# Performance work log

Hardware: AMD Instinct MI355X
Metric: run time of the kernel (lower is better)

Reference implementation:

```python
import math
import jax
import jax.numpy as jnp
from jax import lax
import numpy as np

D_MODEL = 1024
BATCH = 4
SEQ = 4096
DEPTH = 4

GRID_W = 64
CTX_LEN = 256
EPS = 1e-6
N_BRANCH = 3
BRANCH_W = D_MODEL // 2
N_MOD = 9
D_FF = ((8 * D_MODEL // 3 + 255) // 256) * 256
CONV_W = 4
CONV_LEFT = 2
ML_HEADS = 4
ML_DV = BRANCH_W // ML_HEADS
ML_DK = ML_DV // 2
ML_QK = ML_HEADS * ML_DK
ML_V = BRANCH_W
ML_CHUNK = 64
LRU_WIDTH = BRANCH_W
LRU_BLOCKS = 8
LRU_BLOCK = LRU_WIDTH // LRU_BLOCKS
LRU_C = 8.0
DN_HEADS = 4
DN_DV = BRANCH_W // DN_HEADS
DN_DK = DN_DV
DN_K = DN_HEADS * DN_DK
DN_V = BRANCH_W
DN_CHUNK = 64
IN_WIDTHS = (ML_QK, ML_QK, ML_V, ML_V, 4 * ML_HEADS,
             LRU_WIDTH, LRU_WIDTH,
             DN_K, DN_K, DN_V, DN_V, 4 * DN_HEADS,
             N_BRANCH * D_MODEL)
D_IN = sum(IN_WIDTHS)


def rmsnorm(x, g):
    x32 = x.astype(jnp.float32)
    y = x32 * lax.rsqrt(jnp.mean(x32 * x32, axis=-1, keepdims=True) + EPS)
    return (y * g.astype(jnp.float32)).astype(x.dtype)


def l2norm(x):
    x32 = x.astype(jnp.float32)
    return (x32 * lax.rsqrt(jnp.sum(x32 * x32, axis=-1, keepdims=True) + EPS)).astype(x.dtype)


def modulate(x, g, shift, scale):
    return rmsnorm(x, g) * (1 + scale) + shift


def centred_conv(x, w):
    L = x.shape[1]
    xp = jnp.pad(x, ((0, 0), (CONV_LEFT, CONV_W - 1 - CONV_LEFT), (0, 0)))
    return sum(xp[:, j:j + L] * w[j] for j in range(CONV_W))


def to_chunks(a, T):
    B, L = a.shape[:2]
    return jnp.moveaxis(a.reshape((B, L // T, T) + a.shape[2:]), 1, 0)


def from_chunks(a):
    nc, B, T = a.shape[:3]
    return jnp.moveaxis(a, 0, 1).reshape((B, nc * T) + a.shape[3:])


def to_colmajor(a):
    B, S = a.shape[:2]
    rows = S // GRID_W
    a = a.reshape((B, rows, GRID_W) + a.shape[2:])
    return jnp.swapaxes(a, 1, 2).reshape((B, S) + a.shape[3:])


def from_colmajor(a):
    B, S = a.shape[:2]
    rows = S // GRID_W
    a = a.reshape((B, GRID_W, rows) + a.shape[2:])
    return jnp.swapaxes(a, 1, 2).reshape((B, S) + a.shape[3:])


def bidir_prefix(scan_fn, ctx_f, ctx_b, lat_f, lat_b, init):
    flip = lambda t: tuple(jnp.flip(a, axis=1) for a in t)
    st_f, yc_f = scan_fn(ctx_f, init)
    _, yl_f = scan_fn(lat_f, st_f)
    st_b, yc_b = scan_fn(flip(ctx_b), init)
    _, yl_b = scan_fn(flip(lat_b), st_b)
    return yc_f + jnp.flip(yc_b, axis=1), yl_f + jnp.flip(yl_b, axis=1)


def mlstm_scan(inp, state):
    dtype = inp[0].dtype
    q, k, v, ig, fg = (a.astype(jnp.float32) for a in inp)
    T = ML_CHUNK
    causal = jnp.tril(jnp.ones((T, T), dtype=bool))

    def step(carry, blk):
        C, n, m = carry
        qc, kc, vc, ic, fc = blk
        b = jnp.cumsum(jax.nn.log_sigmoid(fc), axis=1)
        logD = b[:, :, None, :] - b[:, None, :, :] + ic[:, None, :, :]
        logD = jnp.where(causal[None, :, :, None], logD, -jnp.inf)
        inter = b + m[:, None, :]
        m_t = jnp.maximum(inter, jnp.max(logD, axis=2))
        w_in = jnp.exp(inter - m_t)
        s = jnp.einsum('bthd,bshd->btsh', qc, kc) * jnp.exp(logD - m_t[:, :, None, :])
        num = jnp.einsum('btsh,bshv->bthv', s, vc) + w_in[..., None] * jnp.einsum('bthd,bhdv->bthv', qc, C)
        den = jnp.sum(s, axis=2) + w_in * jnp.einsum('bthd,bhd->bth', qc, n)
        h = num / jnp.maximum(jnp.abs(den), jnp.exp(-m_t))[..., None]
        bT = b[:, -1]
        log_ws = bT[:, None, :] - b + ic
        m_new = jnp.maximum(bT + m, jnp.max(log_ws, axis=1))
        ws = jnp.exp(log_ws - m_new[:, None, :])
        dec = jnp.exp(bT + m - m_new)
        C = dec[..., None, None] * C + jnp.einsum('bth,bthd,bthv->bhdv', ws, kc, vc)
        n = dec[..., None] * n + jnp.einsum('bth,bthd->bhd', ws, kc)
        return (C, n, m_new), h

    state, h = lax.scan(step, state, tuple(to_chunks(a, T) for a in (q, k, v, ig, fg)))
    return state, from_chunks(h).astype(dtype)


def _mlstm_prep(q, k, v, gt, gate_b):
    B, L, _ = q.shape
    q = q.reshape(B, L, ML_HEADS, ML_DK) * (ML_DK ** -0.5)
    k = k.reshape(B, L, ML_HEADS, ML_DK)
    v = v.reshape(B, L, ML_HEADS, ML_DV)
    gt = gt.reshape(B, L, 4, ML_HEADS) + gate_b
    return (q, k, v, gt[:, :, 0], gt[:, :, 2]), (q, k, v, gt[:, :, 1], gt[:, :, 3])


def _mlstm_out(h, o, norm_g):
    B, L = h.shape[:2]
    h = rmsnorm(h, norm_g.reshape(ML_HEADS, ML_DV)).reshape(B, L, ML_V)
    return h * jax.nn.sigmoid(o)


def mlstm_branch(pc, pl, gate_b, norm_g, with_ctx_out):
    fc, bc = _mlstm_prep(pc[0], pc[1], pc[2], pc[4], gate_b)
    fl, bl = _mlstm_prep(pl[0], pl[1], pl[2], pl[4], gate_b)
    B = pl[0].shape[0]
    init = (jnp.zeros((B, ML_HEADS, ML_DK, ML_DV), jnp.float32),
            jnp.zeros((B, ML_HEADS, ML_DK), jnp.float32),
            jnp.zeros((B, ML_HEADS), jnp.float32))
    hc, hl = bidir_prefix(mlstm_scan, fc, bc, fl, bl, init)
    yc = _mlstm_out(hc, pc[3], norm_g) if with_ctx_out else None
    return yc, _mlstm_out(hl, pl[3], norm_g)


def blockdiag(x, w):
    B, L, C = x.shape
    return jnp.einsum('blni,nij->blnj', x.reshape(B, L, LRU_BLOCKS, LRU_BLOCK), w).reshape(B, L, C)


def lru_scan(inp, h0):
    dtype = inp[1].dtype
    log_a, bx = (a.astype(jnp.float32) for a in inp)
    a = jnp.exp(log_a)
    bx = bx.at[:, 0].add(a[:, 0] * h0)
    comb = lambda l, r: (l[0] * r[0], r[0] * l[1] + r[1])
    _, h = lax.associative_scan(comb, (a, bx), axis=1)
    return h[:, -1], h.astype(dtype)


def _lru_prep(xb, conv_w, conv_b, w_a, b_a, w_x, b_x, lam):
    xc = centred_conv(xb, conv_w) + conv_b

    def direction(d):
        r = jax.nn.sigmoid(blockdiag(xc, w_a[d]) + b_a[d])
        i = jax.nn.sigmoid(blockdiag(xc, w_x[d]) + b_x[d])
        log_a = -LRU_C * jax.nn.softplus(-lam[d]) * r
        return (log_a, jnp.sqrt(-jnp.expm1(2 * log_a)) * (i * xc))

    return direction(0), direction(1)


def lru_branch(pc, pl, conv_w, conv_b, w_a, b_a, w_x, b_x, lam, with_ctx_out):
    fc, bc = _lru_prep(pc[0], conv_w, conv_b, w_a, b_a, w_x, b_x, lam)
    fl, bl = _lru_prep(pl[0], conv_w, conv_b, w_a, b_a, w_x, b_x, lam)
    init = jnp.zeros((pl[0].shape[0], LRU_WIDTH), jnp.float32)
    hc, hl = bidir_prefix(lru_scan, fc, bc, fl, bl, init)
    yc = hc * jax.nn.gelu(pc[1]) if with_ctx_out else None
    return yc, hl * jax.nn.gelu(pl[1])


def gdn_scan(inp, S0):
    dtype = inp[0].dtype
    q, k, v, g, beta = (a.astype(jnp.float32) for a in inp)
    T = DN_CHUNK
    incl = jnp.tril(jnp.ones((T, T), dtype=bool))
    strict = jnp.tril(jnp.ones((T, T), dtype=bool), -1)
    eye = jnp.eye(T, dtype=jnp.float32)

    def step(S, blk):
        qc, kc, vc, gc, bc = blk
        qc, kc, vc = (jnp.swapaxes(a, 1, 2) for a in (qc, kc, vc))
        gc, bc = jnp.swapaxes(gc, 1, 2), jnp.swapaxes(bc, 1, 2)
        G = jnp.cumsum(gc, axis=-1)
        diff = G[..., :, None] - G[..., None, :]
        gam = jnp.where(incl, jnp.exp(jnp.where(incl, diff, 0.0)), 0.0)
        A = jnp.where(strict, bc[..., :, None] * jnp.einsum('bhtd,bhsd->bhts', kc, kc) * gam, 0.0)
        rhs = jnp.concatenate([bc[..., None] * vc, bc[..., None] * kc * jnp.exp(G)[..., None]], axis=-1)
        sol = lax.linalg.triangular_solve(eye + A, rhs, left_side=True, lower=True, unit_diagonal=True)
        u, w = sol[..., :DN_DV], sol[..., DN_DV:]
        vnew = u - jnp.einsum('bhtk,bhkv->bhtv', w, S)
        o = (jnp.exp(G)[..., None] * jnp.einsum('bhtk,bhkv->bhtv', qc, S)
             + jnp.einsum('bhts,bhsv->bhtv', jnp.einsum('bhtk,bhsk->bhts', qc, kc) * gam, vnew))
        GT = G[..., -1]
        S = (jnp.exp(GT)[..., None, None] * S
             + jnp.einsum('bhs,bhsk,bhsv->bhkv', jnp.exp(GT[..., None] - G), kc, vnew))
        return S, jnp.swapaxes(o, 1, 2)

    S, o = lax.scan(step, S0, tuple(to_chunks(a, T) for a in (q, k, v, g, beta)))
    return S, from_chunks(o).astype(dtype)


def _gdn_prep(q, k, v, ba, conv_w, a_log, dt_bias):
    B, L, _ = q.shape
    qkv = jax.nn.silu(centred_conv(jnp.concatenate([q, k, v], axis=-1), conv_w))
    q, k, v = jnp.split(qkv, [DN_K, 2 * DN_K], axis=-1)
    q = l2norm(q.reshape(B, L, DN_HEADS, DN_DK)) * (DN_DK ** -0.5)
    k = l2norm(k.reshape(B, L, DN_HEADS, DN_DK))
    v = v.reshape(B, L, DN_HEADS, DN_DV)
    ba = ba.reshape(B, L, 4, DN_HEADS).astype(jnp.float32)
    beta = jax.nn.sigmoid(ba[:, :, 0:2])
    g = -jnp.exp(a_log.astype(jnp.float32)) * jax.nn.softplus(ba[:, :, 2:4] + dt_bias.astype(jnp.float32))
    return (q, k, v, g[:, :, 0], beta[:, :, 0]), (q, k, v, g[:, :, 1], beta[:, :, 1])


def _gdn_out(o, z, norm_g):
    B, L = o.shape[:2]
    z = z.reshape(B, L, DN_HEADS, DN_DV)
    return (rmsnorm(o, norm_g) * jax.nn.silu(z)).reshape(B, L, DN_V)


def dn_branch(pc, pl, conv_w, a_log, dt_bias, norm_g, with_ctx_out):
    fc, bc = _gdn_prep(pc[0], pc[1], pc[2], pc[4], conv_w, a_log, dt_bias)
    fl, bl = _gdn_prep(to_colmajor(pl[0]), to_colmajor(pl[1]), to_colmajor(pl[2]), to_colmajor(pl[4]),
# ... rest of the reference not shown
```

## Files before the change

kernel.hip:

```cpp
#include <hip/hip_runtime.h>
#include <hip/hip_cooperative_groups.h>
#include <cstdio>
namespace cg = cooperative_groups;

#define LAS __attribute__((address_space(3)))
#define DEVI __device__ __forceinline__
typedef unsigned short bf16_t;
typedef short bf16x8 __attribute__((ext_vector_type(8)));
typedef float f32x4 __attribute__((ext_vector_type(4)));
typedef float f32x2 __attribute__((ext_vector_type(2)));
typedef unsigned u32x4 __attribute__((ext_vector_type(4)));
typedef unsigned u32x2 __attribute__((ext_vector_type(2)));

constexpr int D = 1024, NBATCH = 4, SEQ = 4096, CTXL = 256, DEPTH = 4, DFF = 2816, DINP = 7936;
constexpr int MLAT = NBATCH * SEQ, MTOT = MLAT + NBATCH * CTXL;
constexpr int NCH = 68;
constexpr int C_MLQ = 0, C_MLK = 256, C_MLV = 512, C_MLO = 1024, C_MLG = 1536, C_LRX = 1552, C_LRY = 2064,
              C_DNQ = 2576, C_DNZ = 4112, C_DNBA = 4624, C_GATE = 4640, C_END = 7712;
constexpr float EPS = 1e-6f;

constexpr size_t SZ_WGU = (size_t)2 * DFF * D * 2, SZ_WDN = (size_t)D * DFF * 2;
constexpr size_t WS_MOD = 16384;
constexpr size_t WS_WGU = 1u << 20;
constexpr size_t WS_WDN = WS_WGU + 2 * SZ_WGU;
// ... 204 lines not shown
    float* C; int ldc; int row_base;
    DEVI void operator()(const f32x4 (&acc)[2][2][4][2], const Unit& u, int wr, int wc, int fr, int fq) const {
        const int row0 = u.pm * BM + wr * 64 + fr - row_base, col0 = u.pn * BM + wc * 32 + 4 * fq;
#pragma unroll
        for (int ai = 0; ai < 2; ++ai)
#pragma unroll
            for (int m = 0; m < 4; ++m) { float* rowp = C + (size_t)(row0 + ai * HALF + m * 16) * ldc + col0;
#pragma unroll
                for (int bj = 0; bj < 2; ++bj)
#pragma unroll
                    for (int n = 0; n < 2; ++n)
#pragma unroll
                        for (int e = 0; e < 4; ++e) __hip_atomic_fetch_add(rowp + bj * HALF + n * 16 + e, acc[ai][bj][m][n][e], __ATOMIC_RELAXED, __HIP_MEMORY_SCOPE_AGENT); }
    }
};
struct EpiSwiGLU {
    static constexpr bool PERM = false;
    bf16_t* O; int ldc;
    DEVI void operator()(const f32x4 (&acc)[2][2][4][2], const Unit& u, int wr, int wc, int fr, int fq) const {
        const int row0 = u.pm * BM + wr * 64 + fr, col0 = u.pn * 128 + wc * 32 + 8 * fq;
#pragma unroll
        for (int ai = 0; ai < 2; ++ai)
#pragma unroll
            for (int m = 0; m < 4; ++m) {
                float v[8];
#pragma unroll
                for (int bj = 0; bj < 2; ++bj)
#pragma unroll
                    for (int i = 0; i < 4; ++i) { const float gt = acc[ai][bj][m][0][i], up = acc[ai][bj][m][1][i]; v[bj * 4 + i] = silu(gt) * up; }
                *(u32x4*)(O + (size_t)(row0 + ai * HALF + m * 16) * ldc + col0) = pack8(v);
            }
    }
};
struct EpiInProj {
    static constexpr bool PERM = true;
    bf16_t* O; int ldc;
    DEVI void operator()(const f32x4 (&acc)[2][2][4][2], const Unit& u, int wr, int wc, int fr, int fq) const {
        const int row0 = u.pm * BM + wr * 64 + fr;
#pragma unroll
        for (int bj = 0; bj < 2; ++bj) {
            const int c0 = u.pn * BM + bj * HALF + wc * 32 + 8 * fq;
            int kind = 0;
            if (c0 >= C_MLO && c0 < C_MLG) kind = 1; else if (c0 >= C_LRY && c0 < C_DNQ) kind = 2; else if (c0 >= C_DNZ && c0 < C_DNBA) kind = 3; else if (c0 >= C_GATE) kind = 1;
#define INPROJ_STORE(FN) _Pragma("unroll") for (int ai = 0; ai < 2; ++ai) _Pragma("unroll") for (int m = 0; m < 4; ++m) { float v[8]; \
                _Pragma("unroll") for (int n = 0; n < 2; ++n) _Pragma("unroll") for (int i = 0; i < 4; ++i) { const float x = acc[ai][bj][m][n][i]; v[n * 4 + i] = FN; } \
                *(u32x4*)(O + (size_t)(row0 + ai * HALF + m * 16) * ldc + c0) = pack8(v); }
            if (kind == 0) { INPROJ_STORE(x) } else if (kind == 1) { INPROJ_STORE(sigm(x)) } else if (kind == 2) { INPROJ_STORE(gelu_t(x)) } else { INPROJ_STORE(silu(x)) }
#undef INPROJ_STORE
        }
    }
};
struct EpiBranch {
    static constexpr bool PERM = false;
    const bf16_t* P; float* T; bf16_t* U;
    DEVI void operator()(const f32x4 (&acc)[2][2][4][2], const Unit& u, int wr, int wc, int fr, int fq) const {
        const int row0 = u.pm * BM + wr * 64 + fr, col0 = u.pn * BM + wc * 32 + 4 * fq; const int z = u.z;
#pragma unroll
        for (int ai = 0; ai < 2; ++ai)
#pragma unroll
            for (int mh = 0; mh < 2; ++mh) {
                u32x2 gr[2][2][2]; f32x4 tv[2][2][2];
#pragma unroll
                for (int mm = 0; mm < 2; ++mm) { const size_t row = (size_t)(row0 + ai * HALF + (mh * 2 + mm) * 16);
#pragma unroll
                    for (int bj = 0; bj < 2; ++bj)
#pragma unroll
                        for (int n = 0; n < 2; ++n) { const int col = col0 + bj * HALF + n * 16;
                            gr[mm][bj][n] = *(const u32x2*)(P + row * DINP + C_GATE + z * D + col);
                            tv[mm][bj][n] = (f32x4){0.f, 0.f, 0.f, 0.f};
                            if (z > 0) tv[mm][bj][n] = *(const f32x4*)(T + row * D + col); } }
#pragma unroll
                for (int mm = 0; mm < 2; ++mm) { const size_t row = (size_t)(row0 + ai * HALF + (mh * 2 + mm) * 16);
#pragma unroll
                    for (int bj = 0; bj < 2; ++bj)
#pragma unroll
                        for (int n = 0; n < 2; ++n) { const int col = col0 + bj * HALF + n * 16;
                            const u32x2 g2 = gr[mm][bj][n]; f32x4 a = acc[ai][bj][mh * 2 + mm][n];
                            a[0] *= __uint_as_float(g2[0] << 16); a[1] *= __uint_as_float(g2[0] & 0xffff0000u); a[2] *= __uint_as_float(g2[1] << 16); a[3] *= __uint_as_float(g2[1] & 0xffff0000u);
                            a = a + tv[mm][bj][n];
                            if (z < 2) *(f32x4*)(T + row * D + col) = a;
                            else { u32x2 w; w[0] = pk2(a[0], a[1]); w[1] = pk2(a[2], a[3]); *(u32x2*)(U + row * D + col) = w; } } }
            }
    }
};
}

DEVI int tok_row(bool gdn, int dir, int b, int c, int t) {
    if (c < 4) { int p = c * 64 + t; if (dir) p = 255 - p; return MLAT + b * 256 + p; }
    int p = (c - 4) * 64 + t; if (dir) p = 4095 - p;
    const int s = gdn ? ((p & 63) * 64 + (p >> 6)) : p;
    return b * 4096 + s;
}
DEVI int pos_row(bool gdn, int b, bool isctx, int p) {
    if (isctx) { if (p < 0 || p >= 256) return -1; return MLAT + b * 256 + p; }
    if (p < 0 || p >= 4096) return -1;
    const int s = gdn ? ((p & 63) * 64 + (p >> 6)) : p;
    return b * 4096 + s;
}
DEVI int dir_chunk(int dir, int j) { return dir ? (j < 4 ? 3 - j : 71 - j) : j; }

DEVI int gu_rowmap(int s) {
    const int n = s >= DFF ? 1 : 0, a = s - n * DFF, pn = a >> 7, r = a & 127, wc = r >> 5, fq = (r >> 3) & 3, bj = (r >> 2) & 1, i = r & 3;
    return 256 * pn + 128 * bj + 32 * wc + 16 * n + 4 * fq + i;
}
DEVI void cvt_tile(const float* src, int ldsrc, int Nvalid, int k0, int n0, bf16_t* dst, int lddst, int mode, float* buf, int lane) {
#pragma unroll 4
    for (int it = 0; it < 16; ++it) {
        const int row = it * 4 + (lane >> 4), c4 = (lane & 15) * 4;
        f32x4 v = (f32x4){0.f, 0.f, 0.f, 0.f};
        if (n0 + c4 < Nvalid) v = *(const f32x4*)(src + (size_t)(k0 + row) * ldsrc + n0 + c4);
        float* bp = buf + row * 65 + c4; bp[0] = v[0]; bp[1] = v[1]; bp[2] = v[2]; bp[3] = v[3];
    }
    asm volatile("s_waitcnt lgkmcnt(0)" ::: "memory"); __builtin_amdgcn_wave_barrier();
#pragma unroll 2
    for (int it = 0; it < 8; ++it) {
        const int nc = it * 8 + (lane >> 3), kk = (lane & 7) * 8;
        float f[8];
#pragma unroll
        for (int e = 0; e < 8; ++e) f[e] = buf[(kk + e) * 65 + nc];
        const int drow = mode == 1 ? gu_rowmap(n0 + nc) : (n0 + nc);
        *(u32x4*)(dst + (size_t)drow * lddst + k0 + kk) = pack8(f);
    }
    asm volatile("s_waitcnt lgkmcnt(0)" ::: "memory"); __builtin_amdgcn_wave_barrier();
}
DEVI void convert_phase(const PW& pw0, int l, unsigned char* shm_in, int gwave, int nwaves, int wid, int lane) {
    const PW p{opq64(pw0.ws)};
    unsigned char* shm = opq(shm_in);
    float* buf = (float*)shm + wid * (64 * 65);
    unsigned char* ws = p.ws;
    for (int t = gwave; t < 6880; t += nwaves) {
        int r = t;
        if (r < 2816) { const int f = r / 1408; r -= f * 1408; const int kt = r / 88, ntl = r % 88;
            cvt_tile(pin(7) + ((size_t)(l * 2 + f)) * D * 2 * DFF, 2 * DFF, 2 * DFF, kt * 64, ntl * 64, (bf16_t*)(ws + WS_WGU + f * SZ_WGU), D, 1, buf, lane); continue; }
        r -= 2816;
        if (r < 1408) { const int f = r / 704; r -= f * 704; const int kt = r / 16, ntl = r % 16;
            cvt_tile(pin(8) + ((size_t)(l * 2 + f)) * DFF * D, D, D, kt * 64, ntl * 64, (bf16_t*)(ws + WS_WDN + f * SZ_WDN), DFF, 0, buf, lane); continue; }
        r -= 1408;
        if (r < 1984) { const int kt = r / 124, ntl = r % 124;
            cvt_tile(pin(9) + (size_t)l * D * C_END, C_END, C_END, kt * 64, ntl * 64, (bf16_t*)(ws + WS_WIN), D, 0, buf, lane); continue; }
        r -= 1984;
        if (r < 384) { const int n = r / 128; r -= n * 128; const int kt = r / 16, ntl = r % 16;
            cvt_tile(pin(23) + ((size_t)(l * 3 + n)) * 512 * D, D, D, kt * 64, ntl * 64, (bf16_t*)(ws + WS_WBR) + (size_t)n * D * 512, 512, 0, buf, lane); continue; }
        r -= 384;
        if (r < 256) { const int kt = r / 16, ntl = r % 16;
            cvt_tile(pin(24) + (size_t)l * D * D, D, D, kt * 64, ntl * 64, (bf16_t*)(ws + WS_WOUT), D, 0, buf, lane); continue; }
        r -= 256;
        { const int gate = r >> 4, dn = r & 15;
            cvt_tile(pin(gate ? 16 : 14) + ((size_t)l * 16 + dn) * 4096, 64, 64, 0, 0, (bf16_t*)(ws + WS_WLRU) + (size_t)(gate * 16 + dn) * 4096, 64, 0, buf, lane); }
    }
}

DEVI void mod_phase(const PW& pw0, unsigned char* shm_in, int wv) {
    const PW p{opq64(pw0.ws)};
    unsigned char* shm = opq(shm_in);
    float* sC = (float*)shm;
    float* red = sC + 5 * 1024;
    const int tid = MYTID;
    __syncthreads();
    for (int i = tid; i < 5 * 1024; i += 512) { const int v = i >> 10, k = i & 1023; const float x = v < 4 ? pin(1)[v * 1024 + k] : pin(3)[k]; sC[i] = silu(x); }
    __syncthreads();
    float* MOD = (float*)(p.ws + WS_MOD);
    const int cgp = tid & 15, is = tid >> 4;
    for (int task = blockIdx.x; task < DEPTH * 144; task += gridDim.x) {
        const int l = task / 144, col0 = (task % 144) * 64;
        float acc[5][4];
#pragma unroll
        for (int v = 0; v < 5; ++v)
#pragma unroll
            for (int e = 0; e < 4; ++e) acc[v][e] = 0.f;
        const float* wp = pin(4) + ((size_t)l * 1024 + is * 32) * 9216 + col0 + cgp * 4;
#pragma unroll 8
        for (int r = 0; r < 32; ++r) {
            const f32x4 w = *(const f32x4*)(wp + (size_t)r * 9216);
#pragma unroll
            for (int v = 0; v < 5; ++v) { const float s = sC[v * 1024 + is * 32 + r];
#pragma unroll
                for (int e = 0; e < 4; ++e) acc[v][e] += s * w[e]; }
        }
#pragma unroll
        for (int v = 0; v < 5; ++v)
#pragma unroll
            for (int e = 0; e < 4; ++e) red[tid * 20 + v * 4 + e] = acc[v][e];
        __syncthreads();
        if (tid < 320) { const int v = tid >> 6, c = tid & 63; float s = 0.f;
            for (int k = 0; k < 32; ++k) s += red[(k * 16 + (c >> 2)) * 20 + v * 4 + (c & 3)];
            MOD[((size_t)(l * 5 + v)) * 9216 + col0 + c] = s + pin(5)[(size_t)l * 9216 + col0 + c]; }
        __syncthreads();
    }
}

DEVI void rowwise_phase(const PW& pw0, int mode, int nrows, int l, int kgate, float coef, int gpost_i, int ln, int gpre_i, int kshift, int nzc, int gwave, int nwaves, int lane, int dry = 0) {
    const PW p{opq64(pw0.ws)};
    float* X = (float*)(p.ws + WS_X); float* Xw = dry ? (float*)(p.ws + WS_GN) : X; const float* Y0 = (const float*)(p.ws + WS_Y); const float* YC = (const float*)(p.ws + WS_GB); bf16_t* H = dry ? (bf16_t*)(p.ws + WS_GU) : (bf16_t*)(p.ws + WS_H);
    const float* MOD = (const float*)(p.ws + WS_MOD);
    const int co = lane * 4;
    u32x2 yq[4]; f32x4 xq[4];
#pragma unroll
    for (int i = 0; i < 4; ++i) { yq[i] = (u32x2){0u, 0u}; xq[i] = (f32x4){0.f, 0.f, 0.f, 0.f}; }
    if (mode != 0 && gwave < nrows && gwave < MLAT) {
#pragma unroll
        for (int i = 0; i < 4; ++i) { yq[i] = *(const u32x2*)((const bf16_t*)Y0 + (size_t)gwave * D + co + 256 * i); xq[i] = *(const f32x4*)(X + (size_t)gwave * D + co + 256 * i); }
    }
    for (int row = gwave; row < nrows; row += nwaves) {
        const int v = row < MLAT ? (row >> 12) : 4;
        f32x4 x[4], y[4];
        f32x4 pg[4], pm[4], qg[4], qa[4], qs[4];
        if (mode == 0) {
            const float* src = row < MLAT ? pin(0) + (size_t)row * D : pin(2) + (size_t)(row - MLAT) * D;
#pragma unroll
            for (int i = 0; i < 4; ++i) x[i] = *(const f32x4*)(src + co + 256 * i);
        {
            const float* gp = pin(6) + ((size_t)l * 6 + gpost_i) * D; const float* gt = MOD + ((size_t)(l * 5 + v) * 9 + kgate) * D;
            const float* gq = pin(6) + ((size_t)ln * 6 + gpre_i) * D; const float* sh = MOD + ((size_t)(ln * 5 + v) * 9 + kshift) * D; const float* sc = sh + D;
#pragma unroll
            for (int i = 0; i < 4; ++i) { pg[i] = *(const f32x4*)(gp + co + 256 * i); pm[i] = *(const f32x4*)(gt + co + 256 * i);
                qg[i] = *(const f32x4*)(gq + co + 256 * i); qa[i] = *(const f32x4*)(sh + co + 256 * i); qs[i] = *(const f32x4*)(sc + co + 256 * i); }
        }
        } else {
            if (row >= MLAT) {
                const float* Y = YC + (size_t)(row - MLAT) * D;
#pragma unroll
                for (int ih = 0; ih < 2; ++ih) {
                    f32x4 t[11][2];
#pragma unroll
// ... 259 lines not shown
    for (int c0 = 0; c0 < NCH; c0 += PF) {
#pragma unroll
        for (int u = 0; u < PF; ++u) {
            const int c = c0 + u;
            bf16x8 a[4]; const u32x2 ncur = nn[u]; const float dcur = dn[u];
#pragma unroll
            for (int kk = 0; kk < 4; ++kk) a[kk] = an[u][kk];
            u32x2 sw; sw[0] = pk2(acc[0], acc[1]); sw[1] = pk2(acc[2], acc[3]);
            bf16_t* sb = sS + (c & 1) * (16 * 136);
            *(u32x2*)(sb + fr * 136 + wid * 16 + fq * 4) = sw;
            *(u32x2*)(GN + (size_t)c * 16384 + noff) = sw;
            if (c + PF < NCH) {
#pragma unroll
                for (int kk = 0; kk < 4; ++kk) an[u][kk] = *(const bf16x8*)(GB + (size_t)(c + PF) * 16384 + aoff + kk * 32);
                nn[u] = *(const u32x2*)(GN + (size_t)(c + PF) * 16384 + noff); dn[u] = GDEC[c + PF];
            }
            lbar();
            acc[0] = dcur * acc[0] + __uint_as_float(ncur[0] << 16); acc[1] = dcur * acc[1] + __uint_as_float(ncur[0] & 0xffff0000u);
            acc[2] = dcur * acc[2] + __uint_as_float(ncur[1] << 16); acc[3] = dcur * acc[3] + __uint_as_float(ncur[1] & 0xffff0000u);
#pragma unroll
            for (int kk = 0; kk < 4; ++kk) acc = MFMA16(a[kk], ldfrag(sb, 136, 0, kk * 32, lane), acc);
        }
    }
    lbar();
}

DEVI void gdn_out_item(const PW& pw0, int l, int item, unsigned char* shm_in, int wv, int dry = 0) {
    const PW p{opq64(pw0.ws)};
    unsigned char* shm = opq(shm_in);
    const int tid = MYTID, wid = __builtin_amdgcn_readfirstlane(tid >> 6), lane = tid & 63, fr = lane & 15, fq = lane >> 4;
    const int j = item % NCH, h = (item / NCH) & 3, b = item / (NCH * 4);
    bf16_t* P = (bf16_t*)(p.ws + WS_P);
    bf16_t* sQ = (bf16_t*)shm;
    bf16_t* sK = (bf16_t*)(shm + 17408);
    bf16_t* sST = (bf16_t*)(shm + 34816);
    bf16_t* sW = (bf16_t*)(shm + 69632);
    bf16_t* sVN = (bf16_t*)(shm + 87040);
    bf16_t* sA2 = (bf16_t*)(shm + 105472);
    float* sO = (float*)(shm + 114688);
    float* sc = (float*)(shm + 148480);
#pragma unroll 1
    for (int dir = 0; dir < 2; ++dir) {
        const int c = dir_chunk(dir, j);
        const int it2 = ((dir * 4 + b) * 4 + h) * NCH + c;
        if (tid < 257) sc[tid] = ((const float*)(p.ws + WS_GATES))[(size_t)it2 * 320 + tid];
        gdn_load(P, pin(19) + (size_t)l * 4 * 1536, b, c, h, dir, 1 | 2, sQ, sK, nullptr, nullptr, tid);
        const bf16_t* GS = (const bf16_t*)(p.ws + WS_GN) + (size_t)it2 * 16384;
        const bf16_t* GW = (const bf16_t*)(p.ws + WS_H) + (size_t)it2 * 8192;
        const bf16_t* GU = (const bf16_t*)(p.ws + WS_GU) + (size_t)it2 * 8192;
#pragma unroll
        for (int r = 0; r < 4; ++r) { const int idx = tid + 512 * r, row = idx >> 4, cg8 = (idx & 15) * 8; *(u32x4*)(sST + row * 136 + cg8) = *(const u32x4*)(GS + row * 128 + cg8); }
#pragma unroll
        for (int r = 0; r < 2; ++r) { const int idx = tid + 512 * r, row = idx >> 4, cg8 = (idx & 15) * 8; *(u32x4*)(sW + row * 136 + cg8) = *(const u32x4*)(GW + row * 128 + cg8); }
        lbar();
        {
            const int mt = wid;
#pragma unroll
            for (int nt = 0; nt < 4; ++nt) {
                f32x4 a = (f32x4){0.f, 0.f, 0.f, 0.f};
#pragma unroll
                for (int kk = 0; kk < 4; ++kk) a = MFMA16(ldfrag(sST, 136, mt * 16, kk * 32, lane), ldfrag(sW, 136, nt * 16, kk * 32, lane), a);
                const int t = nt * 16 + fr, e0 = mt * 16 + fq * 4;
                const u32x2 ur = *(const u32x2*)(GU + t * 128 + e0);
                sVN[(e0 + 0) * 72 + t] = (bf16_t)f2bf(__uint_as_float(ur[0] << 16) - a[0]); sVN[(e0 + 1) * 72 + t] = (bf16_t)f2bf(__uint_as_float(ur[0] & 0xffff0000u) - a[1]);
                sVN[(e0 + 2) * 72 + t] = (bf16_t)f2bf(__uint_as_float(ur[1] << 16) - a[2]); sVN[(e0 + 3) * 72 + t] = (bf16_t)f2bf(__uint_as_float(ur[1] & 0xffff0000u) - a[3]);
            }
#pragma unroll
            for (int ti = 0; ti < 2; ++ti) {
                const int tile = wid * 2 + ti, m2 = tile >> 2, n2 = tile & 3;
                f32x4 a = (f32x4){0.f, 0.f, 0.f, 0.f};
#pragma unroll
                for (int kk = 0; kk < 4; ++kk) a = MFMA16(ldfrag(sQ, 136, m2 * 16, kk * 32, lane), ldfrag(sK, 136, n2 * 16, kk * 32, lane), a);
                const int s = n2 * 16 + fr;
#pragma unroll
                for (int jj = 0; jj < 4; ++jj) { const int t = m2 * 16 + fq * 4 + jj; sA2[t * 72 + s] = (bf16_t)f2bf(s <= t ? a[jj] * __expf(sc[t] - sc[s]) : 0.f); }
            }
        }
        lbar();
        {
            const int nt = wid;
#pragma unroll
            for (int mt = 0; mt < 4; ++mt) {
                f32x4 a = (f32x4){0.f, 0.f, 0.f, 0.f};
#pragma unroll
                for (int kk = 0; kk < 4; ++kk) a = MFMA16(ldfrag(sQ, 136, mt * 16, kk * 32, lane), ldfrag(sST, 136, nt * 16, kk * 32, lane), a);
#pragma unroll
                for (int jj = 0; jj < 4; ++jj) a[jj] *= sc[128 + mt * 16 + fq * 4 + jj];
#pragma unroll
                for (int kk = 0; kk < 2; ++kk) a = MFMA16(ldfrag(sA2, 72, mt * 16, kk * 32, lane), ldfrag(sVN, 72, nt * 16, kk * 32, lane), a);
                const int e = nt * 16 + fr;
#pragma unroll
                for (int jj = 0; jj < 4; ++jj) { const int t = mt * 16 + fq * 4 + jj; const int i = dir ? 63 - t : t; if (dir) sO[i * 132 + e] += a[jj]; else sO[i * 132 + e] = a[jj]; }
            }
        }
        lbar();
    }
    {
        const int i = tid >> 3, e0 = (tid & 7) * 16;
        float v[16], ss = 0.f;
#pragma unroll
        for (int e = 0; e < 16; ++e) { v[e] = sO[i * 132 + e0 + e]; ss += v[e] * v[e]; }
        ss += __shfl_xor(ss, 1, 64); ss += __shfl_xor(ss, 2, 64); ss += __shfl_xor(ss, 4, 64);
        const float rs = rsqrtf(ss * (1.f / 128.f) + EPS);
        const int row = tok_row(true, 0, b, j, i);
        bf16_t* zp = P + (size_t)row * DINP + C_DNZ + h * 128 + e0;
        const float* g = pin(22) + l * 128 + e0;
#pragma unroll
        for (int half = 0; half < 2; ++half) {
            float z[8]; unpack8(*(const u32x4*)(zp + half * 8), z); float o[8];
#pragma unroll
            for (int e = 0; e < 8; ++e) o[e] = v[half * 8 + e] * rs * g[half * 8 + e] * z[e];
            bf16_t* zd = dry ? (bf16_t*)(p.ws + WS_GB) + (size_t)row * 512 + h * 128 + e0 : zp;
            *(u32x4*)(zd + half * 8) = pack8(o);
        }
    }
    lbar();
// ... 180 lines not shown
            *(u32x4*)(od + half * 8) = pack8(o);
        }
    }
    lbar();
}

DEVI void lru_item(const PW& pw0, int l, int item, int mode, unsigned char* shm_in, int wv, int dry = 0) {
    const PW p{opq64(pw0.ws)};
    unsigned char* shm = opq(shm_in);
    const int tid = MYTID, wid = __builtin_amdgcn_readfirstlane(tid >> 6), lane = tid & 63, fr = lane & 15, fq = lane >> 4;
    const int n4 = item & 3, j = (item >> 2) % NCH, b = (item >> 2) / NCH; const bool isctx = j < 4;
    bf16_t* P = (bf16_t*)(p.ws + WS_P);
    bf16_t* sX = (bf16_t*)shm;
    const int p0 = (isctx ? j : j - 4) * 64;
    const float* cw = pin(12) + (size_t)l * 4 * 512; const float* cb = pin(13) + (size_t)l * 512;
    {
        const int ch = lane * 8, i0 = wid * 8;
        f32x4 w[4][2];
#pragma unroll
        for (int jj = 0; jj < 4; ++jj) { w[jj][0] = *(const f32x4*)(cw + jj * 512 + ch); w[jj][1] = *(const f32x4*)(cw + jj * 512 + ch + 4); }
        const f32x4 b0 = *(const f32x4*)(cb + ch), b1 = *(const f32x4*)(cb + ch + 4);
        u32x4 raw[11];
#pragma unroll
        for (int r = 0; r < 11; ++r) { const int row = pos_row(false, b, isctx, p0 + i0 + r - 2);
            raw[r] = (u32x4){0u, 0u, 0u, 0u}; if (row >= 0) raw[r] = *(const u32x4*)(P + (size_t)row * DINP + C_LRX + ch); }
#pragma unroll
        for (int i = 0; i < 8; ++i) {
            float a[8] = {b0[0], b0[1], b0[2], b0[3], b1[0], b1[1], b1[2], b1[3]};
#pragma unroll
            for (int jj = 0; jj < 4; ++jj) { float x[8]; unpack8(raw[i + jj], x);
#pragma unroll
                for (int e = 0; e < 4; ++e) { a[e] += w[jj][0][e] * x[e]; a[4 + e] += w[jj][1][e] * x[4 + e]; } }
            *(u32x4*)(sX + (i0 + i) * 520 + ch) = pack8(a);
        }
    }
    lbar();
    const int blk = wid;
    const bf16_t* WL = (const bf16_t*)(p.ws + WS_WLRU);
    float* LAGG = (float*)(p.ws + WS_SM + SM_LAGG);
    {
        const int ch = blk * 64 + n4 * 16 + fr;
        float hsum[4][4];
#pragma unroll
        for (int mt = 0; mt < 4; ++mt)
#pragma unroll
            for (int jj = 0; jj < 4; ++jj) hsum[mt][jj] = 0.f;
#pragma unroll
        for (int dir = 0; dir < 2; ++dir) {
            const bf16_t* wa = WL + (size_t)(0 * 16 + dir * 8 + blk) * 4096 + (n4 * 16 + fr) * 64 + fq * 8;
            const bf16_t* wx = WL + (size_t)(1 * 16 + dir * 8 + blk) * 4096 + (n4 * 16 + fr) * 64 + fq * 8;
            bf16x8 ba[2], bx[2];
#pragma unroll
            for (int kk = 0; kk < 2; ++kk) { ba[kk] = *(const bf16x8*)(wa + kk * 32); bx[kk] = *(const bf16x8*)(wx + kk * 32); }
            const float bias_a = pin(15)[(size_t)l * 1024 + dir * 512 + ch], bias_x = pin(17)[(size_t)l * 1024 + dir * 512 + ch];
            const float cl = -8.f * softplus(-pin(18)[(size_t)l * 1024 + dir * 512 + ch]);
            float av[4][4], bv[4][4];
#pragma unroll
            for (int mt = 0; mt < 4; ++mt) {
                f32x4 aa = (f32x4){0.f, 0.f, 0.f, 0.f}, ax = aa;
#pragma unroll
                for (int kk = 0; kk < 2; ++kk) { const bf16x8 af = ldfrag(sX, 520, mt * 16, blk * 64 + kk * 32, lane); aa = MFMA16(af, ba[kk], aa); ax = MFMA16(af, bx[kk], ax); }
#pragma unroll
                for (int jj = 0; jj < 4; ++jj) {
                    const int t = mt * 16 + fq * 4 + jj;
                    const float rr = sigm(aa[jj] + bias_a), ii = sigm(ax[jj] + bias_x), la = cl * rr;
                    const float ea = __expf(la);
                    av[mt][jj] = ea;
                    bv[mt][jj] = __builtin_amdgcn_sqrtf(fmaxf(1.f - ea * ea, 0.f)) * ii * bf2f(sX[t * 520 + ch]);
                }
            }
            const int c = dir_chunk(dir, j);
            const size_t aidx = (((size_t)dir * 4 + b) * NCH + c) * 512 + ch;
            float hin = mode ? LAGG[aidx * 2] : 0.f;
            float Pc = 1.f, Hc = 0.f;
#pragma unroll
            for (int mi = 0; mi < 4; ++mi) {
                const int mt = dir ? 3 - mi : mi;
                float Pl = 1.f, Hl = 0.f;
#pragma unroll
                for (int ji = 0; ji < 4; ++ji) { const int jj = dir ? 3 - ji : ji; Pl = av[mt][jj] * Pl; Hl = av[mt][jj] * Hl + bv[mt][jj]; }
                float Pq[4], Hq[4];
#pragma unroll
                for (int q = 0; q < 4; ++q) { Pq[q] = __shfl(Pl, fr + 16 * q, 64); Hq[q] = __shfl(Hl, fr + 16 * q, 64); }
                if (mode == 0) {
#pragma unroll
                    for (int qi = 0; qi < 4; ++qi) { const int q = dir ? 3 - qi : qi; Hc = Pq[q] * Hc + Hq[q]; Pc = Pq[q] * Pc; }
                } else {
                    float hh = hin;
                    float hme = hin;
#pragma unroll
                    for (int qi = 0; qi < 4; ++qi) { const int q = dir ? 3 - qi : qi; if (q == fq) hme = hh; hh = Pq[q] * hh + Hq[q]; }
                    hin = hh;
#pragma unroll
                    for (int ji = 0; ji < 4; ++ji) { const int jj = dir ? 3 - ji : ji; hme = av[mt][jj] * hme + bv[mt][jj]; hsum[mt][jj] += hme; }
                }
            }
            if (mode == 0 && fq == 0) { LAGG[aidx * 2] = Pc; LAGG[aidx * 2 + 1] = Hc; }
        }
        if (mode == 1) {
#pragma unroll
            for (int mt = 0; mt < 4; ++mt)
#pragma unroll
                for (int jj = 0; jj < 4; ++jj) { const int i = mt * 16 + fq * 4 + jj; const int row = pos_row(false, b, isctx, p0 + i);
                    hsum[mt][jj] *= bf2f(P[(size_t)row * DINP + C_LRY + ch]); }
#pragma unroll
            for (int mt = 0; mt < 4; ++mt)
#pragma unroll
                for (int jj = 0; jj < 4; ++jj) { const int i = mt * 16 + fq * 4 + jj; const int row = pos_row(false, b, isctx, p0 + i);
                    bf16_t* yp = P + (size_t)row * DINP + C_LRY + ch; bf16_t* yd = dry ? (bf16_t*)(p.ws + WS_GB) + (size_t)row * 512 + ch : yp; *yd = (bf16_t)f2bf(hsum[mt][jj]); }
        }
    }
    lbar();
}
DEVI void lru_seq(const PW& pw0, int gtid, int nthreads) {
    const PW p{opq64(pw0.ws)};
    float* LAGG = (float*)(p.ws + WS_SM + SM_LAGG);
    for (int g = gtid; g < 4096; g += nthreads) {
        const int ch = g & 511, db = g >> 9;
        float h = 0.f;
        for (int c0 = 0; c0 < NCH; c0 += 17) {
            f32x2 v[17];
#pragma unroll
            for (int u = 0; u < 17; ++u) v[u] = *(const f32x2*)(LAGG + (((size_t)db * NCH + c0 + u) * 512 + ch) * 2);
#pragma unroll
            for (int u = 0; u < 17; ++u) { LAGG[(((size_t)db * NCH + c0 + u) * 512 + ch) * 2] = h; h = v[u][0] * h + v[u][1]; }
        }
// ... 87 lines not shown
    extern __shared__ __attribute__((aligned(16))) unsigned char shm[];
    cg::grid_group grid = cg::this_grid();
    const int wv = __builtin_amdgcn_readfirstlane(threadIdx.x >> 6);
    const int G = gridDim.x, nwaves = G * 8, nthreads = G * 512;
#define TIDS const int tid = MYTID, wid = tid >> 6, lane = tid & 63, gwave = blockIdx.x * 8 + wid, gtid = blockIdx.x * 512 + tid; (void)gtid; (void)gwave; (void)lane;
    LAS unsigned char* lds = (LAS unsigned char*)shm;
#define WSQ unsigned char* ws = opq64(pw.ws); bf16_t* Hb = (bf16_t*)(ws + WS_H); bf16_t* Pb = (bf16_t*)(ws + WS_P); float* Yb = (float*)(ws + WS_Y); (void)Hb; (void)Pb; (void)Yb;

    const PW pw{p.ws};
    unsigned* bar = (unsigned*)p.ws;
    volatile LAS unsigned* xst = (volatile LAS unsigned*)((LAS unsigned char*)shm + (LDS_BYTES - 16));
    if (threadIdx.x == 0) { xst[0] = 0u; xst[1] = 0u; (void)xb_add(&bar[XB_XCNT(xb_xcc_id())], 1u); }
    __syncthreads();
    for (int rep = 0; rep < REP_CVT; ++rep) {
    mod_phase(pw, shm, wv);
    { TIDS convert_phase(pw, 0, shm, gwave, nwaves, wid, lane); }
    }
    grid.sync();
    { TIDS rowwise_phase(pw, 0, MTOT, 0, 0, 0.f, 0, 0, 0, 0, 0, gwave, nwaves, lane); }
    gsync(bar, xst, G, wv);

#pragma unroll 1
    for (int l = 0; l < DEPTH; ++l) {
        const bool last = l == DEPTH - 1;
#pragma unroll 1
        for (int f = 0; f < 2; ++f) {
            if (f == 1) {
                { WSQ pg8::Gemm g{Hb, (const bf16_t*)(ws + WS_WIN), 68, 31, D, D, 1, 0, 0, 0, 0, D, 0}; pg8::Order S; S.init(68, 31, 1, G, blockIdx.x);
                  pg8::EpiInProj E{Pb, DINP}; for (int rep = 0; rep < REP_GEMM; ++rep) pg8::gemm_phase(lds, g, S, E, wv); }
                gsync(bar, xst, G, wv);
                { TIDS gate_phase(pw, l, gwave, nwaves, lane); }
                gsync(bar, xst, G, wv);
#pragma unroll 1
                for (int rep2 = 0; rep2 < REP_PREPSEQ; ++rep2) {
#pragma unroll 1
                for (int rep = 0; rep < REP_PREP; ++rep)
                {
                    for (int it = blockIdx.x; it < 2176; it += G) for (int r3 = 0; r3 < REP_GDNP; ++r3) gdn_prep_item(pw, l, it, shm, wv);
                    for (int it = (blockIdx.x + G / 2) % G; it < 2176; it += G) for (int r3 = 0; r3 < REP_MLP; ++r3) ml_prep_item(pw, l, it, shm, wv);
                    for (int it = (blockIdx.x + G / 4) % G; it < 1088; it += G) for (int r3 = 0; r3 < REP_LRU0; ++r3) lru_item(pw, l, it, 0, shm, wv);
                }
                gsync(bar, xst, G, wv);
                for (int u = blockIdx.x; u < 256; u += G) gdn_seq_unit(pw, u, shm, wv);
                { TIDS ml_seq(pw, gtid, nthreads); }
                { TIDS lru_seq(pw, gtid, nthreads); }
                gsync(bar, xst, G, wv);
                }
                for (int it = blockIdx.x; it < 1088; it += G) { if (last && (it % NCH) < 4) continue; if (DRY_GO) gdn_out_item(pw, l, it, shm, wv, 1); gdn_out_item(pw, l, it, shm, wv); }
                for (int it = (blockIdx.x + G / 4) % G; it < 1088; it += G) { if (last && (it % NCH) < 4) continue; if (DRY_MO) ml_out_item(pw, l, it, shm, wv, 1); ml_out_item(pw, l, it, shm, wv); }
                for (int it = (blockIdx.x + G / 2) % G; it < 1088; it += G) { if (last && ((it >> 2) % NCH) < 4) continue; if (DRY_LO) lru_item(pw, l, it, 1, shm, wv, 1); lru_item(pw, l, it, 1, shm, wv); }
                gsync(bar, xst, G, wv);
                const int nM = last ? 64 : 68;
                { WSQ pg8::Gemm g{Pb, (const bf16_t*)(ws + WS_WBR), nM, 4, 512, DINP, 3, C_MLO, C_LRY, C_DNZ, D * 512, 512, 0}; pg8::Order S; S.init(nM, 4, 3, G, blockIdx.x);
                  pg8::EpiBranch E{Pb, Yb, Hb}; for (int rep = 0; rep < REP_BR; ++rep) pg8::gemm_phase(lds, g, S, E, wv); }
                gsync(bar, xst, G, wv);
                { WSQ pg8::Gemm g{Hb, (const bf16_t*)(ws + WS_WOUT), 64, 4, D, D, 1, 0, 0, 0, 0, D, 0}; pg8::Order S; S.init(64, 4, 1, G, blockIdx.x);
                  pg8::EpiBf16Y E{(bf16_t*)Yb, D}; for (int rep = 0; rep < REP_GEMM; ++rep) pg8::gemm_phase(lds, g, S, E, wv); }
                if (!last) { WSQ pg8::Gemm g{Hb, (const bf16_t*)(ws + WS_WOUT), 4, 4, 256, D, 4, 0, 0, 0, 256, D, 256}; pg8::Order S; S.init(4, 4, 4, G, blockIdx.x, 64, 1);
                  pg8::EpiF32 E{(float*)(ws + WS_GB), D, MLAT, (size_t)1024 * D}; pg8::gemm_phase(lds, g, S, E, wv); }
                gsync(bar, xst, G, wv);
                { TIDS if (DRY_ROW) { rowwise_phase(pw, 1, nM * 256, l, 5, 1.f, 3, l, 4, 6, 4, gwave, nwaves, lane, 1); } rowwise_phase(pw, 1, nM * 256, l, 5, 1.f, 3, l, 4, 6, 4, gwave, nwaves, lane); }
                gsync(bar, xst, G, wv);
            }
            const int nM = (last && f == 1) ? 64 : 68;
            { WSQ pg8::Gemm g{Hb, (const bf16_t*)(ws + WS_WGU + f * SZ_WGU), nM, 22, D, D, 1, 0, 0, 0, 0, D, 0}; pg8::Order S; S.init(nM, 22, 1, G, blockIdx.x);
              pg8::EpiSwiGLU E{Pb, DFF}; for (int rep = 0; rep < REP_GU; ++rep) pg8::gemm_phase(lds, g, S, E, wv); }
            gsync(bar, xst, G, wv);
            { WSQ pg8::Gemm g{Pb, (const bf16_t*)(ws + WS_WDN + f * SZ_WDN), 64, 4, DFF, DFF, 1, 0, 0, 0, 0, DFF, 0}; pg8::Order S; S.init(64, 4, 1, G, blockIdx.x);
              pg8::EpiBf16Y E{(bf16_t*)Yb, D}; for (int rep = 0; rep < REP_DN; ++rep) pg8::gemm_phase(lds, g, S, E, wv); }
            if (nM == 68) { WSQ pg8::Gemm g{Pb, (const bf16_t*)(ws + WS_WDN + f * SZ_WDN), 4, 4, 256, DFF, 11, 0, 0, 0, 256, DFF, 256}; pg8::Order S; S.init(4, 4, 11, G, blockIdx.x, 64, 1);
              pg8::EpiF32 E{(float*)(ws + WS_GB), D, MLAT, (size_t)1024 * D}; for (int rep = 0; rep < REP_DNC; ++rep) pg8::gemm_phase(lds, g, S, E, wv); }
            gsync(bar, xst, G, wv);
            if (f == 0) { TIDS if (DRY_ROW) { rowwise_phase(pw, 1, nM * 256, l, 2, 0.5f, 1, l, 2, 3, 11, gwave, nwaves, lane, 1); } rowwise_phase(pw, 1, nM * 256, l, 2, 0.5f, 1, l, 2, 3, 11, gwave, nwaves, lane); }
            else if (!last) { { TIDS if (DRY_ROW) { rowwise_phase(pw, 1, nM * 256, l, 8, 0.5f, 5, l + 1, 0, 0, 11, gwave, nwaves, lane, 1); } rowwise_phase(pw, 1, nM * 256, l, 8, 0.5f, 5, l + 1, 0, 0, 11, gwave, nwaves, lane); } for (int rep = 0; rep < REP_CVT; ++rep) { TIDS convert_phase(pw, l + 1, shm, gwave, nwaves, wid, lane); } }
            else { TIDS rowwise_phase(pw, 2, MLAT, l, 8, 0.5f, 5, 0, 0, 0, 0, gwave, nwaves, lane); }
            gsync(bar, xst, G, wv);
        }
    }
}

extern "C" void kernel_launch(void* const* d_in, const int* in_sizes, int n_in, void* d_out, int out_size, void* d_ws, size_t ws_size, hipStream_t stream) {
    static int grid = 0;
    if (grid == 0) {
        if (n_in != 25 || ws_size < WS_END) { fprintf(stderr, "kernel_launch: unexpected n_in %d or ws_size %zu (need %zu)\n", n_in, ws_size, (size_t)WS_END); grid = -1; return; }
        int dev = 0, cus = 0, per_cu = 0;
        hipGetDevice(&dev); hipDeviceGetAttribute(&cus, hipDeviceAttributeMultiprocessorCount, dev);
        if (hipFuncSetAttribute((const void*)mega, hipFuncAttributeMaxDynamicSharedMemorySize, LDS_BYTES) != hipSuccess) { fprintf(stderr, "kernel_launch: hipFuncSetAttribute failed\n"); grid = -1; return; }
        if (hipOccupancyMaxActiveBlocksPerMultiprocessor(&per_cu, (const void*)mega, 512, LDS_BYTES) != hipSuccess || per_cu < 1) { fprintf(stderr, "kernel_launch: occupancy query failed (%d)\n", per_cu); per_cu = 1; }
        (void)hipGetLastError();
        grid = cus * per_cu;
    }
    if (grid < 0) return;
    if (hipMemsetAsync(d_ws, 0, 16384, stream) != hipSuccess) { fprintf(stderr, "kernel_launch: memset failed\n"); return; }
    Params p{};
    for (int i = 0; i < 25; ++i) p.in[i] = (const float*)d_in[i];
    p.out = (float*)d_out; p.ws = (unsigned char*)d_ws;
    void* args[] = {&p};
    hipError_t e = hipLaunchCooperativeKernel((const void*)mega, dim3(grid), dim3(512), args, LDS_BYTES, stream);
    if (e != hipSuccess) fprintf(stderr, "cooperative launch failed: %s (grid %d)\n", hipGetErrorString(e), grid);
}
```

Baseline: 8.650 ms.

## Store branch partial sums in bf16 and hoist global loads ahead of barriers

The branch-merge GEMM epilogue now keeps its running partial sum across the three branches in bf16 instead of fp32, halving that scratch traffic at the cost of extra rounding between branch accumulations. Separately, the weight-conversion tile issues all its global loads before the LDS stores, a DeltaNet block prefetches its U fragment before the LDS barrier, and an LRU item loads its carried state earlier. The modulation GEMV unroll factor is also raised. These are mostly latency-hiding tweaks plus one bandwidth cut, with some added register pressure.

```diff
diff --git a/kernel.hip b/kernel.hip
--- a/kernel.hip
+++ b/kernel.hip
@@ -280,14 +280,15 @@
 };
 struct EpiBranch {
     static constexpr bool PERM = false;
-    const bf16_t* P; float* T; bf16_t* U;
+    const bf16_t* P; bf16_t* T; bf16_t* U;
     DEVI void operator()(const f32x4 (&acc)[2][2][4][2], const Unit& u, int wr, int wc, int fr, int fq) const {
         const int row0 = u.pm * BM + wr * 64 + fr, col0 = u.pn * BM + wc * 32 + 4 * fq; const int z = u.z;
+        bf16_t* dst = z < 2 ? T : U;
 #pragma unroll
         for (int ai = 0; ai < 2; ++ai)
 #pragma unroll
             for (int mh = 0; mh < 2; ++mh) {
-                u32x2 gr[2][2][2]; f32x4 tv[2][2][2];
+                u32x2 gr[2][2][2], tv[2][2][2];
 #pragma unroll
                 for (int mm = 0; mm < 2; ++mm) { const size_t row = (size_t)(row0 + ai * HALF + (mh * 2 + mm) * 16);
 #pragma unroll
@@ -295,19 +296,18 @@
 #pragma unroll
                         for (int n = 0; n < 2; ++n) { const int col = col0 + bj * HALF + n * 16;
                             gr[mm][bj][n] = *(const u32x2*)(P + row * DINP + C_GATE + z * D + col);
-                            tv[mm][bj][n] = (f32x4){0.f, 0.f, 0.f, 0.f};
-                            if (z > 0) tv[mm][bj][n] = *(const f32x4*)(T + row * D + col); } }
+                            tv[mm][bj][n] = (u32x2){0u, 0u};
+                            if (z > 0) tv[mm][bj][n] = *(const u32x2*)(T + row * D + col); } }
 #pragma unroll
                 for (int mm = 0; mm < 2; ++mm) { const size_t row = (size_t)(row0 + ai * HALF + (mh * 2 + mm) * 16);
 #pragma unroll
                     for (int bj = 0; bj < 2; ++bj)
 #pragma unroll
                         for (int n = 0; n < 2; ++n) { const int col = col0 + bj * HALF + n * 16;
-                            const u32x2 g2 = gr[mm][bj][n]; f32x4 a = acc[ai][bj][mh * 2 + mm][n];
-                            a[0] *= __uint_as_float(g2[0] << 16); a[1] *= __uint_as_float(g2[0] & 0xffff0000u); a[2] *= __uint_as_float(g2[1] << 16); a[3] *= __uint_as_float(g2[1] & 0xffff0000u);
-                            a = a + tv[mm][bj][n];
-                            if (z < 2) *(f32x4*)(T + row * D + col) = a;
-                            else { u32x2 w; w[0] = pk2(a[0], a[1]); w[1] = pk2(a[2], a[3]); *(u32x2*)(U + row * D + col) = w; } } }
+                            const u32x2 g2 = gr[mm][bj][n], t2 = tv[mm][bj][n]; f32x4 a = acc[ai][bj][mh * 2 + mm][n];
+                            a[0] = a[0] * __uint_as_float(g2[0] << 16) + __uint_as_float(t2[0] << 16); a[1] = a[1] * __uint_as_float(g2[0] & 0xffff0000u) + __uint_as_float(t2[0] & 0xffff0000u);
+                            a[2] = a[2] * __uint_as_float(g2[1] << 16) + __uint_as_float(t2[1] << 16); a[3] = a[3] * __uint_as_float(g2[1] & 0xffff0000u) + __uint_as_float(t2[1] & 0xffff0000u);
+                            u32x2 w; w[0] = pk2(a[0], a[1]); w[1] = pk2(a[2], a[3]); *(u32x2*)(dst + row * D + col) = w; } }
             }
     }
 };
@@ -332,12 +332,17 @@
     return 256 * pn + 128 * bj + 32 * wc + 16 * n + 4 * fq + i;
 }
 DEVI void cvt_tile(const float* src, int ldsrc, int Nvalid, int k0, int n0, bf16_t* dst, int lddst, int mode, float* buf, int lane) {
-#pragma unroll 4
+    f32x4 vv[16];
+#pragma unroll
     for (int it = 0; it < 16; ++it) {
         const int row = it * 4 + (lane >> 4), c4 = (lane & 15) * 4;
-        f32x4 v = (f32x4){0.f, 0.f, 0.f, 0.f};
-        if (n0 + c4 < Nvalid) v = *(const f32x4*)(src + (size_t)(k0 + row) * ldsrc + n0 + c4);
-        float* bp = buf + row * 65 + c4; bp[0] = v[0]; bp[1] = v[1]; bp[2] = v[2]; bp[3] = v[3];
+        vv[it] = (f32x4){0.f, 0.f, 0.f, 0.f};
+        if (n0 + c4 < Nvalid) vv[it] = *(const f32x4*)(src + (size_t)(k0 + row) * ldsrc + n0 + c4);
+    }
+#pragma unroll
+    for (int it = 0; it < 16; ++it) {
+        const int row = it * 4 + (lane >> 4), c4 = (lane & 15) * 4;
+        float* bp = buf + row * 65 + c4; bp[0] = vv[it][0]; bp[1] = vv[it][1]; bp[2] = vv[it][2]; bp[3] = vv[it][3];
     }
     asm volatile("s_waitcnt lgkmcnt(0)" ::: "memory"); __builtin_amdgcn_wave_barrier();
 #pragma unroll 2
@@ -397,7 +402,7 @@
 #pragma unroll
             for (int e = 0; e < 4; ++e) acc[v][e] = 0.f;
         const float* wp = pin(4) + ((size_t)l * 1024 + is * 32) * 9216 + col0 + cgp * 4;
-#pragma unroll 8
+#pragma unroll 16
         for (int r = 0; r < 32; ++r) {
             const f32x4 w = *(const f32x4*)(wp + (size_t)r * 9216);
 #pragma unroll
@@ -763,16 +768,19 @@
         for (int r = 0; r < 4; ++r) { const int idx = tid + 512 * r, row = idx >> 4, cg8 = (idx & 15) * 8; *(u32x4*)(sST + row * 136 + cg8) = *(const u32x4*)(GS + row * 128 + cg8); }
 #pragma unroll
         for (int r = 0; r < 2; ++r) { const int idx = tid + 512 * r, row = idx >> 4, cg8 = (idx & 15) * 8; *(u32x4*)(sW + row * 136 + cg8) = *(const u32x4*)(GW + row * 128 + cg8); }
+        u32x2 ur4[4];
+#pragma unroll
+        for (int nt = 0; nt < 4; ++nt) ur4[nt] = *(const u32x2*)(GU + (nt * 16 + fr) * 128 + wid * 16 + fq * 4);
         lbar();
         {
             const int mt = wid;
 #pragma unroll
             for (int nt = 0; nt < 4; ++nt) {
+                const u32x2 ur = ur4[nt];
                 f32x4 a = (f32x4){0.f, 0.f, 0.f, 0.f};
 #pragma unroll
                 for (int kk = 0; kk < 4; ++kk) a = MFMA16(ldfrag(sST, 136, mt * 16, kk * 32, lane), ldfrag(sW, 136, nt * 16, kk * 32, lane), a);
                 const int t = nt * 16 + fr, e0 = mt * 16 + fq * 4;
-                const u32x2 ur = *(const u32x2*)(GU + t * 128 + e0);
                 sVN[(e0 + 0) * 72 + t] = (bf16_t)f2bf(__uint_as_float(ur[0] << 16) - a[0]); sVN[(e0 + 1) * 72 + t] = (bf16_t)f2bf(__uint_as_float(ur[0] & 0xffff0000u) - a[1]);
                 sVN[(e0 + 2) * 72 + t] = (bf16_t)f2bf(__uint_as_float(ur[1] << 16) - a[2]); sVN[(e0 + 3) * 72 + t] = (bf16_t)f2bf(__uint_as_float(ur[1] & 0xffff0000u) - a[3]);
             }
@@ -1059,6 +1067,9 @@
             bf16x8 ba[2], bx[2];
 #pragma unroll
             for (int kk = 0; kk < 2; ++kk) { ba[kk] = *(const bf16x8*)(wa + kk * 32); bx[kk] = *(const bf16x8*)(wx + kk * 32); }
+            const int c = dir_chunk(dir, j);
+            const size_t aidx = (((size_t)dir * 4 + b) * NCH + c) * 512 + ch;
+            const float hin0 = mode ? LAGG[aidx * 2] : 0.f;
             const float bias_a = pin(15)[(size_t)l * 1024 + dir * 512 + ch], bias_x = pin(17)[(size_t)l * 1024 + dir * 512 + ch];
             const float cl = -8.f * softplus(-pin(18)[(size_t)l * 1024 + dir * 512 + ch]);
             float av[4][4], bv[4][4];
@@ -1076,9 +1087,7 @@
                     bv[mt][jj] = __builtin_amdgcn_sqrtf(fmaxf(1.f - ea * ea, 0.f)) * ii * bf2f(sX[t * 520 + ch]);
                 }
             }
-            const int c = dir_chunk(dir, j);
-            const size_t aidx = (((size_t)dir * 4 + b) * NCH + c) * 512 + ch;
-            float hin = mode ? LAGG[aidx * 2] : 0.f;
+            float hin = hin0;
             float Pc = 1.f, Hc = 0.f;
 #pragma unroll
             for (int mi = 0; mi < 4; ++mi) {
@@ -1272,7 +1281,7 @@
                 gsync(bar, xst, G, wv);
                 const int nM = last ? 64 : 68;
                 { WSQ pg8::Gemm g{Pb, (const bf16_t*)(ws + WS_WBR), nM, 4, 512, DINP, 3, C_MLO, C_LRY, C_DNZ, D * 512, 512, 0}; pg8::Order S; S.init(nM, 4, 3, G, blockIdx.x);
-                  pg8::EpiBranch E{Pb, Yb, Hb}; for (int rep = 0; rep < REP_BR; ++rep) pg8::gemm_phase(lds, g, S, E, wv); }
+                  pg8::EpiBranch E{Pb, (bf16_t*)Yb, Hb}; for (int rep = 0; rep < REP_BR; ++rep) pg8::gemm_phase(lds, g, S, E, wv); }
                 gsync(bar, xst, G, wv);
                 { WSQ pg8::Gemm g{Hb, (const bf16_t*)(ws + WS_WOUT), 64, 4, D, D, 1, 0, 0, 0, 0, D, 0}; pg8::Order S; S.init(64, 4, 1, G, blockIdx.x);
                   pg8::EpiBf16Y E{(bf16_t*)Yb, D}; for (int rep = 0; rep < REP_GEMM; ++rep) pg8::gemm_phase(lds, g, S, E, wv); }
```

Result: no change. 8.506 ms (-1.7%).
